# Kernel optimization log

Measured on AMD Instinct MI355X. Metric: run time of the kernel, lower is better.

The kernel has to match this reference:

```python
import math
import jax, jax.numpy as jnp
from jax import lax

D_MODEL = 1024
BATCH = 8
SEQ = 4096
DEPTH = 2

CTX_LEN = 256
GRID_W = 64
N_HEADS = 8
QK_NOPE = 64
QK_ROPE = 32
V_DIM = 64
Q_LORA = 256
KV_LORA = 256
ROPE_THETA = 10000.0
Q_BLOCK = 128
ATTN_SCALE = 1.0 / math.sqrt(QK_NOPE + QK_ROPE)
CONV_WIDTH = 512
CONV_K = 3
S5_WIDTH = 512
S5_GROUP = 16
S5_GROUPS = S5_WIDTH // S5_GROUP
S5_STATE = 64
DT_MIN = 1e-3
DT_MAX = 1e-1
N_BRANCH = 3
D_FF = 4 * D_MODEL
EPS = 1e-6
OFF_Q = 0
OFF_KV = OFF_Q + Q_LORA
OFF_PE = OFF_KV + KV_LORA
OFF_CB = OFF_PE + QK_ROPE
OFF_CC = OFF_CB + CONV_WIDTH
OFF_CX = OFF_CC + CONV_WIDTH
OFF_S5 = OFF_CX + CONV_WIDTH
OFF_G = OFF_S5 + S5_WIDTH
IN_COLS = OFF_G + N_BRANCH * D_MODEL


def rms_norm(x, g):
    xf = x.astype(jnp.float32)
    y = xf * lax.rsqrt(jnp.mean(xf * xf, axis=-1, keepdims=True) + EPS)
    return (y * g.astype(jnp.float32)).astype(x.dtype)


def modulate(x, shift, scale):
    return x * (1 + scale) + shift


def squared_relu_mlp(x, w1, w2):
    return jnp.square(jax.nn.relu(x @ w1)) @ w2


def axial_rope_tables(n_tokens, dtype):
    rows = n_tokens // GRID_W
    row = jnp.repeat(jnp.arange(rows), GRID_W)
    col = jnp.tile(jnp.arange(GRID_W), rows)
    pos = jnp.stack([row, col], axis=-1).astype(jnp.float32)
    n_freq = QK_ROPE // 4
    inv = ROPE_THETA ** (-jnp.arange(n_freq, dtype=jnp.float32) / n_freq)
    ang = pos[:, :, None, None] * inv[None, None, None, :]
    ang = jnp.broadcast_to(ang, (n_tokens, 2, 2, n_freq)).reshape(n_tokens, QK_ROPE)
    return jnp.cos(ang).astype(dtype), jnp.sin(ang).astype(dtype)


def apply_rope(x, cos, sin):
    xr = x.reshape(x.shape[:-1] + (2, 2, QK_ROPE // 4))
    rot = jnp.concatenate([-xr[..., 1:, :], xr[..., :1, :]], axis=-2).reshape(x.shape)
    return x * cos + rot * sin


def mla_queries(z_q, q_norm, w_uq, rope):
    b, n, _ = z_q.shape
    q = (rms_norm(z_q, q_norm) @ w_uq).reshape(b, n, N_HEADS, QK_NOPE + QK_ROPE).transpose(0, 2, 1, 3)
    q_nope, q_pe = q[..., :QK_NOPE], q[..., QK_NOPE:]
    if rope is not None:
        q_pe = apply_rope(q_pe, rope[0], rope[1])
    return jnp.concatenate([q_nope, q_pe], axis=-1)


def mla_keys_values(z_kv, z_pe, kv_norm, w_ukv, rope):
    b, n, _ = z_kv.shape
    kv = (rms_norm(z_kv, kv_norm) @ w_ukv).reshape(b, n, N_HEADS, QK_NOPE + V_DIM).transpose(0, 2, 1, 3)
    k_nope, v = kv[..., :QK_NOPE], kv[..., QK_NOPE:]
    k_pe = z_pe[:, None]
    if rope is not None:
        k_pe = apply_rope(k_pe, rope[0], rope[1])
    k = jnp.concatenate([k_nope, jnp.broadcast_to(k_pe, (b, N_HEADS, n, QK_ROPE))], axis=-1)
    return k, v


def softmax_attend(q, k, v):
    s = jnp.einsum('bhqd,bhkd->bhqk', q, k).astype(jnp.float32) * ATTN_SCALE
    p = jax.nn.softmax(s, axis=-1).astype(v.dtype)
    return jnp.einsum('bhqk,bhkd->bhqd', p, v)


def blocked_attend(q, k, v):
    b, h, n, dk = q.shape
    nb = n // Q_BLOCK
    qb = q.reshape(b, h, nb, Q_BLOCK, dk).transpose(2, 0, 1, 3, 4)
    ob = lax.map(lambda qi: softmax_attend(qi, k, v), qb)
    return ob.transpose(1, 2, 0, 3, 4).reshape(b, h, n, V_DIM)


def merge_heads(o):
    b, h, n, d = o.shape
    return o.transpose(0, 2, 1, 3).reshape(b, n, h * d)


def short_conv(z_b, z_c, z_x, conv_w, conv_w_out):
    u = z_c * z_x
    n = u.shape[1]
    pad = CONV_K // 2
    up = jnp.pad(u, ((0, 0), (pad, pad), (0, 0)))
    y = up[:, 0:n] * conv_w[0]
    for j in range(1, CONV_K):
        y = y + up[:, j:j + n] * conv_w[j]
    return (z_b * y) @ conv_w_out


def cmul(ar, ai, br, bi):
    return ar * br - ai * bi, ar * bi + ai * br


def s5_discretise(a_re, a_im, log_dt, b_re, b_im):
    dt = jnp.exp(log_dt.astype(jnp.float32))[:, None]
    a_re = a_re.astype(jnp.float32)
    a_im = a_im.astype(jnp.float32)
    mag = jnp.exp(dt * a_re)
    ab_re, ab_im = mag * jnp.cos(dt * a_im), mag * jnp.sin(dt * a_im)
    den = a_re * a_re + a_im * a_im
    nr, ni = ab_re - 1.0, ab_im
    f_re = (nr * a_re + ni * a_im) / den
    f_im = (ni * a_re - nr * a_im) / den
    bb_re, bb_im = cmul(f_re[..., None], f_im[..., None], b_re.astype(jnp.float32), b_im.astype(jnp.float32))
    return ab_re, ab_im, bb_re, bb_im


def diag_scan(ab_re, ab_im, b_re, b_im):
    n = b_re.shape[1]
    a_re = jnp.broadcast_to(ab_re, (1, n) + ab_re.shape)
    a_im = jnp.broadcast_to(ab_im, (1, n) + ab_im.shape)

    def combine(e1, e2):
        a1r, a1i, b1r, b1i = e1
        a2r, a2i, b2r, b2i = e2
        ar, ai = cmul(a2r, a2i, a1r, a1i)
        br, bi = cmul(a2r, a2i, b1r, b1i)
        return ar, ai, br + b2r, bi + b2i

    _, _, s_re, s_im = lax.associative_scan(combine, (a_re, a_im, b_re, b_im), axis=1)
    return s_re, s_im


def s5_direction(u_c, u_l, a_re, a_im, log_dt, b_re, b_im, c_re, c_im, reverse, need_ctx_out):
    ab_re, ab_im, bb_re, bb_im = s5_discretise(a_re, a_im, log_dt, b_re, b_im)
    c_re = c_re.astype(jnp.float32)
    c_im = c_im.astype(jnp.float32)

    def flip(t):
        return t[:, ::-1] if reverse else t

    def drive(u):
        return jnp.einsum('blgc,gpc->blgp', u, bb_re), jnp.einsum('blgc,gpc->blgp', u, bb_im)

    def readout(s_re, s_im):
        return jnp.einsum('gcp,blgp->blgc', c_re, s_re) - jnp.einsum('gcp,blgp->blgc', c_im, s_im)

    bc_re, bc_im = drive(flip(u_c))
    sc_re, sc_im = diag_scan(ab_re, ab_im, bc_re, bc_im)
    i_re, i_im = cmul(ab_re, ab_im, sc_re[:, -1], sc_im[:, -1])
    bl_re, bl_im = drive(flip(u_l))
    bl_re = bl_re.at[:, 0].add(i_re)
    bl_im = bl_im.at[:, 0].add(i_im)
    sl_re, sl_im = diag_scan(ab_re, ab_im, bl_re, bl_im)
    y_l = flip(readout(sl_re, sl_im))
    y_c = flip(readout(sc_re, sc_im)) if need_ctx_out else None
    return y_l, y_c


def s5_branch(u_c, u_l, a_re, a_im, log_dt, b_re, b_im, c_re, c_im, s5_d, w_glu, need_ctx_out):
    dtype = u_l.dtype

    def groups(u):
        return u.astype(jnp.float32).reshape(u.shape[0], u.shape[1], S5_GROUPS, S5_GROUP)

    gc, gl = groups(u_c), groups(u_l)
    d = s5_d.astype(jnp.float32).reshape(S5_GROUPS, S5_GROUP)
    y_l = d * gl
    y_c = d * gc if need_ctx_out else None
    for direction in range(2):
        yl_d, yc_d = s5_direction(gc, gl, a_re[direction], a_im[direction], log_dt[direction],
                                  b_re[direction], b_im[direction], c_re[direction], c_im[direction],
                                  direction == 1, need_ctx_out)
        y_l = y_l + yl_d
        if need_ctx_out:
            y_c = y_c + yc_d

    def glu(y):
        z = jax.nn.gelu(y.reshape(y.shape[0], y.shape[1], S5_WIDTH)).astype(dtype) @ w_glu
        return z[..., :D_MODEL] * jax.nn.sigmoid(z[..., D_MODEL:])

    return glu(y_l), (glu(y_c) if need_ctx_out else None)


def gated_merge(z_gate, y_att, y_conv, y_s5, w_out):
    b, n, _ = z_gate.shape
    g = jax.nn.sigmoid(z_gate).reshape(b, n, N_BRANCH, D_MODEL)
    return (g[:, :, 0] * y_att + g[:, :, 1] * y_conv + g[:, :, 2] * y_s5) @ w_out


def token_mixers(xn, hn, w_in, q_norm, w_uq, kv_norm, w_ukv, w_o, conv_w, conv_w_out,
                 a_re, a_im, log_dt, b_re, b_im, c_re, c_im, s5_d, w_glu, w_out, rope, need_ctx_out):
    zx = xn @ w_in
    if need_ctx_out:
        zh = hn @ w_in
        zh_kvpe, zh_s5 = zh[..., OFF_KV:OFF_CB], zh[..., OFF_S5:OFF_G]
    else:
        zh_kvpe = hn @ w_in[:, OFF_KV:OFF_CB]
        zh_s5 = hn @ w_in[:, OFF_S5:OFF_G]
    k_c, v_c = mla_keys_values(zh_kvpe[..., :KV_LORA], zh_kvpe[..., KV_LORA:], kv_norm, w_ukv, None)
    k_x, v_x = mla_keys_values(zx[..., OFF_KV:OFF_PE], zx[..., OFF_PE:OFF_CB], kv_norm, w_ukv, rope)
    q_x = mla_queries(zx[..., OFF_Q:OFF_KV], q_norm, w_uq, rope)
    k_all = jnp.concatenate([k_c, k_x], axis=2)
    v_all = jnp.concatenate([v_c, v_x], axis=2)
    att_x = merge_heads(blocked_attend(q_x, k_all, v_all)) @ w_o
    conv_x = short_conv(zx[..., OFF_CB:OFF_CC], zx[..., OFF_CC:OFF_CX], zx[..., OFF_CX:OFF_S5], conv_w, conv_w_out)
    s5_x, s5_h = s5_branch(zh_s5, zx[..., OFF_S5:OFF_G], a_re, a_im, log_dt, b_re, b_im, c_re, c_im,
                           s5_d, w_glu, need_ctx_out)
    y_x = gated_merge(zx[..., OFF_G:], att_x, conv_x, s5_x, w_out)
    if not need_ctx_out:
        return y_x, None
    q_h = mla_queries(zh[..., OFF_Q:OFF_KV], q_norm, w_uq, None)
    att_h = merge_heads(softmax_attend(q_h, k_c, v_c)) @ w_o
    conv_h = short_conv(zh[..., OFF_CB:OFF_CC], zh[..., OFF_CC:OFF_CX], zh[..., OFF_CX:OFF_S5], conv_w, conv_w_out)
    y_h = gated_merge(zh[..., OFF_G:], att_h, conv_h, s5_h, w_out)
    return y_x, y_h


def setup_inputs(seed: int = 0) -> dict:
    key = jax.random.key(seed)
    ks = jax.random.split(key, 32)
    f32 = jnp.float32

    def nrm(k, shape, scale):
        return jax.random.normal(k, shape, f32) * scale

    def gain(k, shape):
        return 1.0 + 0.02 * jax.random.normal(k, shape, f32)

    n_idx = jnp.arange(S5_STATE, dtype=f32)
    s5_a_re = -0.5 + 0.01 * jax.random.normal(ks[14], (DEPTH, 2, S5_GROUPS, S5_STATE), f32)
    s5_a_im = math.pi * n_idx + 0.01 * jax.random.normal(ks[15], (DEPTH, 2, S5_GROUPS, S5_STATE), f32)
    s5_log_dt = jax.random.uniform(ks[16], (DEPTH, 2, S5_GROUPS), f32, math.log(DT_MIN), math.log(DT_MAX))
    return {
        'x': nrm(ks[0], (BATCH, SEQ, D_MODEL), 1.0),
        'c': nrm(ks[1], (BATCH, D_MODEL), 1.0),
        'ctx': nrm(ks[2], (BATCH, CTX_LEN, D_MODEL), 1.0),
        'c_ctx': nrm(ks[3], (D_MODEL,), 1.0),
# ... rest of the reference not shown
```

## Files before the change

kernel.hip:

```cpp
#include <hip/hip_runtime.h>
#include <hip/hip_cooperative_groups.h>
#include <stdint.h>
#include <cstdio>
namespace cg = cooperative_groups;

typedef unsigned short bf16_t;
typedef short bf16x8 __attribute__((ext_vector_type(8)));
typedef float f32x4 __attribute__((ext_vector_type(4)));
typedef unsigned u32x4 __attribute__((ext_vector_type(4)));
typedef unsigned u32x2 __attribute__((ext_vector_type(2)));
#define DEV __device__ __forceinline__

constexpr int MLAT = 32768, MCTX = 2048, MALL = 34816;
constexpr int LDZ = 2816, ZQ = 0, ZKV = 256, ZCB = 512, ZCC = 1024, ZCX = 1536, ZS5 = 2048, ZPE = 2560;
constexpr int ZCV = 0, ZAO = 512, ZS5A = 1024, ZMG = 1536;
constexpr int NKEY = 4352;
constexpr int NCH = 1088;
constexpr float EPSN = 1e-6f;

constexpr size_t OFF_MOD  = 0;
constexpr size_t OFF_ROPE = OFF_MOD + 2ull * 9 * 6144 * 4;
constexpr size_t OFF_KTAB = OFF_ROPE + 4096;
constexpr size_t OFF_XC   = OFF_KTAB + 32ull * 2 * 32 * 256 * 4;
constexpr size_t OFF_S    = OFF_XC + 2048ull * 1024 * 4;
constexpr size_t OFF_WIN  = OFF_S + (size_t)NCH * 8192 * 2;
constexpr size_t OFF_WUQ  = OFF_WIN + 5888ull * 1024 * 2;
constexpr size_t OFF_WUKV = OFF_WUQ + 768ull * 256 * 2;
constexpr size_t OFF_WO   = OFF_WUKV + 1024ull * 256 * 2;
constexpr size_t OFF_WC   = OFF_WO + 1024ull * 512 * 2;
constexpr size_t OFF_WGLU = OFF_WC + 1024ull * 512 * 2;
constexpr size_t OFF_WOUT = OFF_WGLU + 2048ull * 512 * 2;
constexpr size_t OFF_W1   = OFF_WOUT + 1024ull * 1024 * 2;
constexpr size_t OFF_W2   = OFF_W1 + 4096ull * 1024 * 2;
constexpr size_t OFF_MT   = OFF_W2 + 1024ull * 4096 * 2;
constexpr size_t OFF_ET   = OFF_MT + 32ull * 512 * 512 * 2;
constexpr size_t OFF_FT   = OFF_ET + 32ull * 512 * 256 * 2;
constexpr size_t OFF_XN   = OFF_FT + 32ull * 256 * 512 * 2;
constexpr size_t OFF_Z    = OFF_XN + (size_t)MALL * 1024 * 2;
constexpr size_t OFF_Q    = OFF_Z + (size_t)MALL * LDZ * 2;
constexpr size_t OFF_K    = OFF_Q + 64ull * NKEY * 96 * 2;
constexpr size_t OFF_VT   = OFF_K + 64ull * NKEY * 96 * 2;
constexpr size_t WS_NEED  = OFF_VT + 64ull * 64 * NKEY * 2;
constexpr size_t OFF_T    = OFF_Q;
constexpr size_t OFF_MG   = OFF_T + (size_t)MALL * 1024 * 2;
static_assert(OFF_MG + (size_t)MALL * 1024 * 2 <= WS_NEED, "merge temporaries overflow");
constexpr size_t OFF_BAR  = WS_NEED;
constexpr size_t BAR_BYTES = 3456 * 4;
constexpr size_t OFF_SSQ  = OFF_BAR + 16384;
constexpr size_t WS_TOTAL = OFF_SSQ + (size_t)MALL * 2 * 4;
static_assert((size_t)MALL * 4096 * 2 <= OFF_VT - OFF_Z, "H alias too big");

#ifdef DUP_PH
#define DUPN(ph) ((ph) == DUP_PH ? 1 : 0)
#else
#define DUPN(ph) 0
#endif
struct P {
  const float *x, *c, *ctx, *c_ctx, *ada_w, *ada_b, *norm_mix, *w_in, *q_norm, *w_uq, *kv_norm, *w_ukv, *w_o, *conv_w, *conv_w_out,
      *a_re, *a_im, *log_dt, *b_re, *b_im, *c_re, *c_im, *s5_d, *w_glu, *w_out, *norm_mlp, *w1, *w2, *norm_final;
  float* out; char* ws;
};

DEV int get_tid() { int t; asm volatile("v_mov_b32 %0, %1" : "=v"(t) : "v"((int)(threadIdx.x & 255))); return t; }
DEV int vbsel() { return __builtin_amdgcn_readfirstlane((int)(threadIdx.x >> 8)); }
DEV int vbid() { return (int)blockIdx.x * 2 + vbsel(); }
DEV int vgrid() { return (int)gridDim.x * 2; }
DEV int vboff() { return vbsel() * 81920; }
DEV int rounds_of(int total) { const int vg = vgrid(); int r = 0; for (int t = 0; t < total; t += vg) ++r; return r; }
typedef const __attribute__((address_space(4))) P* KP;
#if defined(__HIP_DEVICE_COMPILE__)
DEV P ldp(KP k) { asm volatile("" : "+s"(k)); return *k; }
#else
DEV P ldp(KP k) { return P{}; }
#endif
DEV unsigned pk_bf16(float lo, float hi) { unsigned r; asm("v_cvt_pk_bf16_f32 %0, %1, %2" : "=v"(r) : "v"(lo), "v"(hi)); return r; }
DEV float bflo(unsigned w) { return __uint_as_float(w << 16); }
DEV float bfhi(unsigned w) { return __uint_as_float(w & 0xffff0000u); }
DEV float sigm(float x) { return __builtin_amdgcn_rcpf(1.0f + __builtin_amdgcn_exp2f(x * -1.4426950408889634f)); }
DEV float wave_sum(float v) {
#pragma unroll
  for (int o = 32; o > 0; o >>= 1) v += __shfl_xor(v, o);
  return v;
// ... 157 lines not shown
      PG8_WAIT_V(8); PG8_WAIT_L(0); PG8_BAR; PG8_MMA(1, 0, At, B0); PG8_MMA(1, 1, At, B1); PG8_BAR; PG8_SCHED;
      PG8_LDB(B0, 1, 0); PG8_LDB(B1, 1, 1); PG8_SCHED; PG8_LDA(At, 1, 0); PG8_STAGE(PG8_SA(0, 1), a2 + hstepA, voffA);
      PG8_WAIT_V(8); PG8_WAIT_L(0); PG8_BAR; PG8_MMA(0, 0, At, B0); PG8_MMA(0, 1, At, B1); PG8_BAR; PG8_SCHED;
      PG8_LDA(At, 1, 1); PG8_STAGE(PG8_SB(1, 0), b3, voffB); PG8_STAGE(PG8_SB(1, 1), b3 + hstepB, voffB); PG8_STAGE(PG8_SA(1, 0), a3, voffA);
      PG8_WAIT_V(8); PG8_WAIT_L(0); PG8_BAR; PG8_MMA(1, 0, At, B0); PG8_MMA(1, 1, At, B1); PG8_BAR; PG8_SCHED;
    }
    if (wr == 0) PG8_BAR;
    E(acc, cur, wr, wc, fr, fq);
    if (!has_next) break;
#pragma unroll
    for (int a = 0; a < 2; ++a)
#pragma unroll
      for (int b = 0; b < 2; ++b)
#pragma unroll
        for (int m = 0; m < 4; ++m)
#pragma unroll
          for (int n = 0; n < 2; ++n) acc[a][b][m][n] = (f32x4){0.f, 0.f, 0.f, 0.f};
    cur = nxt; cA = nA; cB = nB; ++ui;
    if (wr == 1) PG8_BAR;
  }
  PG8_WAIT_V(0);
  PG8_BAR;
#undef PG8_SA
#undef PG8_SB
#undef PG8_STAGE
#undef PG8_LDA
#undef PG8_LDB
#undef PG8_MMA
#undef PG8_WAIT_V
#undef PG8_WAIT_L
#undef PG8_BAR
#undef PG8_SCHED
}
struct Job { const bf16_t* A; const bf16_t* Bt; long lda; int M, N, K, mode; bf16_t* O; long ldc; const bf16_t* T; const float* slat; const float* sctx; float* dlat; float* dctx; const float* modg;
             long segstride, pnstrideA; int rows; float* ssq; bf16_t* O2; };
struct EpiRT {
  static constexpr bool PERM = true;
  int mode; bf16_t* O; long ldc; const bf16_t* T; const float* slat; const float* sctx; float* dlat; float* dctx; const float* modg; int rows; float* ssq; bf16_t* O2;
  DEV void operator()(const f32x4 (&acc)[2][2][4][2], const Unit& u, int wr, int wc, int fr, int fq) const {
    const int row00 = u.pm * BM + wr * 64 + fr, col00 = u.pn * BM + wc * 32 + 8 * fq;
    if (mode == 5) {
      const bool lat = u.pm * BM < MLAT; const int bi = lat ? (u.pm * BM) >> 12 : 8;
      const float* sb = lat ? slat : sctx - (size_t)MLAT * 1024; float* db = lat ? dlat : dctx - (size_t)MLAT * 1024;
      f32x4 g[2][2];
#pragma unroll
      for (int bj = 0; bj < 2; ++bj) { const float* mg = modg + (size_t)bi * 6144 + col00 + bj * HALF; g[bj][0] = *(const f32x4*)mg; g[bj][1] = *(const f32x4*)(mg + 4); }
#pragma unroll
      for (int ai = 0; ai < 2; ++ai)
#pragma unroll
        for (int mp = 0; mp < 2; ++mp) {
          f32x4 x[4][2];
#pragma unroll
          for (int c = 0; c < 4; ++c) { const float* s = sb + (size_t)(row00 + ai * HALF + (2 * mp + (c >> 1)) * 16) * 1024 + col00 + (c & 1) * HALF; x[c][0] = *(const f32x4*)s; x[c][1] = *(const f32x4*)(s + 4); }
#pragma unroll
          for (int c = 0; c < 4; ++c) { float* d = db + (size_t)(row00 + ai * HALF + (2 * mp + (c >> 1)) * 16) * 1024 + col00 + (c & 1) * HALF;
            *(f32x4*)d = x[c][0] + g[c & 1][0] * acc[ai][c & 1][2 * mp + (c >> 1)][0]; *(f32x4*)(d + 4) = x[c][1] + g[c & 1][1] * acc[ai][c & 1][2 * mp + (c >> 1)][1]; }
        }
      return;
    }
    if (mode >= 1 && mode <= 3) {
#pragma unroll
      for (int b0 = 0; b0 < 16; b0 += 6) {
          u32x4 tv[6], ov[6];
#pragma unroll
          for (int c = 0; c < 6; ++c) if (b0 + c < 16) {
            const int cc = b0 + c, ai = cc >> 3, m = (cc >> 1) & 3, bj = cc & 1;
            const size_t row = (size_t)(row00 + ai * HALF + m * 16); const int col = col00 + bj * HALF;
            if (mode >= 2) tv[c] = *(const u32x4*)(T + row * 1024 + col);
            if (mode != 2) ov[c] = *(const u32x4*)(O + row * ldc + col);
          }
#pragma unroll
          for (int c = 0; c < 6; ++c) if (b0 + c < 16) {
            const int cc = b0 + c, ai = cc >> 3, m = (cc >> 1) & 3, bj = cc & 1;
            const size_t row = (size_t)(row00 + ai * HALF + m * 16); const int col = col00 + bj * HALF;
            f32x4 v0 = acc[ai][bj][m][0], v1 = acc[ai][bj][m][1];
#pragma unroll
            for (int r = 0; r < 4; ++r) { v0[r] = sigm(v0[r]); v1[r] = sigm(v1[r]); }
            if (mode >= 2) { const u32x4 t = tv[c];
              v0[0] *= bflo(t.x); v0[1] *= bfhi(t.x); v0[2] *= bflo(t.y); v0[3] *= bfhi(t.y); v1[0] *= bflo(t.z); v1[1] *= bfhi(t.z); v1[2] *= bflo(t.w); v1[3] *= bfhi(t.w); }
            if (mode == 1) { const u32x4 o = ov[c];
              v0[0] *= bflo(o.x); v0[1] *= bfhi(o.x); v0[2] *= bflo(o.y); v0[3] *= bfhi(o.y); v1[0] *= bflo(o.z); v1[1] *= bfhi(o.z); v1[2] *= bflo(o.w); v1[3] *= bfhi(o.w); }
            if (mode == 3) { const u32x4 o = ov[c];
              v0[0] += bflo(o.x); v0[1] += bfhi(o.x); v0[2] += bflo(o.y); v0[3] += bfhi(o.y); v1[0] += bflo(o.z); v1[1] += bfhi(o.z); v1[2] += bflo(o.w); v1[3] += bfhi(o.w); }
            *(u32x4*)(O + row * ldc + col) = (u32x4){pk_bf16(v0[0], v0[1]), pk_bf16(v0[2], v0[3]), pk_bf16(v1[0], v1[1]), pk_bf16(v1[2], v1[3])};
          }
        }
      return;
    }
    float rsv[2][4];
    if (mode >= 6) {
#pragma unroll
      for (int ai = 0; ai < 2; ++ai)
#pragma unroll
        for (int m = 0; m < 4; ++m) { const int row = row00 + ai * HALF + m * 16; rsv[ai][m] = row < rows ? ssq[(size_t)row * 2 + (mode - 6)] : 1.0f; }
#pragma unroll
      for (int ai = 0; ai < 2; ++ai)
#pragma unroll
        for (int m = 0; m < 4; ++m) rsv[ai][m] = rsqrtf(rsv[ai][m] * (1.0f / 256.0f) + EPSN);
    }
#pragma unroll
    for (int ai = 0; ai < 2; ++ai)
#pragma unroll
      for (int m = 0; m < 4; ++m) {
        const int row = row00 + ai * HALF + m * 16;
#pragma unroll
        for (int bj = 0; bj < 2; ++bj) {
          const int col = col00 + bj * HALF;
          f32x4 v0 = acc[ai][bj][m][0], v1 = acc[ai][bj][m][1];
          if (mode >= 6) {
            if (row < rows) {
              int bb, tok; const bool lat = row < MLAT;
              if (lat) { bb = row >> 12; tok = row & 4095; } else { const int cr = row - MLAT; bb = cr >> 8; tok = cr & 255; }
              if (mode == 6) {
                const float rs = rsv[ai][m] * (0.10206207261596577f * 1.4426950408889634f);
                const int h = col / 96, d = col - h * 96;
                v0 = v0 * rs; v1 = v1 * rs;
                if (d >= 64 && lat) {
                  const int pp = d - 64, a = pp >> 4, f0 = (pp & 15) >> 1, pos = a ? (tok & 63) : (tok >> 6);
                  const float pr = (float)pos * 0.15915494309189535f;
                  const float i0 = f0 ? 0.01f : 1.0f, i1 = f0 ? 0.0031622776601683794f : 0.31622776601683794f, i2 = f0 ? 0.001f : 0.1f, i3 = f0 ? 0.00031622776601683794f : 0.031622776601683794f;
                  const float2 c0 = make_float2(__builtin_amdgcn_cosf(pr * i0), __builtin_amdgcn_sinf(pr * i0)), c1 = make_float2(__builtin_amdgcn_cosf(pr * i1), __builtin_amdgcn_sinf(pr * i1));
                  const float2 c2 = make_float2(__builtin_amdgcn_cosf(pr * i2), __builtin_amdgcn_sinf(pr * i2)), c3 = make_float2(__builtin_amdgcn_cosf(pr * i3), __builtin_amdgcn_sinf(pr * i3));
                  const float t0 = v0[0] * c0.x - v0[1] * c0.y, t1 = v0[1] * c0.x + v0[0] * c0.y, t2 = v0[2] * c1.x - v0[3] * c1.y, t3 = v0[3] * c1.x + v0[2] * c1.y;
                  const float t4 = v1[0] * c2.x - v1[1] * c2.y, t5 = v1[1] * c2.x + v1[0] * c2.y, t6 = v1[2] * c3.x - v1[3] * c3.y, t7 = v1[3] * c3.x + v1[2] * c3.y;
                  v0 = (f32x4){t0, t1, t2, t3}; v1 = (f32x4){t4, t5, t6, t7};
                }
                const int qrow = lat ? tok : 4096 + tok;
                *(u32x4*)(O + ((size_t)(bb * 8 + h) * NKEY + qrow) * 96 + d) = (u32x4){pk_bf16(v0[0], v0[1]), pk_bf16(v0[2], v0[3]), pk_bf16(v1[0], v1[1]), pk_bf16(v1[2], v1[3])};
              } else {
                const float rs = rsv[ai][m];
                const int h = col >> 7, dd = col & 127, key = lat ? 256 + tok : tok;
                v0 = v0 * rs; v1 = v1 * rs;
                const unsigned w0 = pk_bf16(v0[0], v0[1]), w1 = pk_bf16(v0[2], v0[3]), w2 = pk_bf16(v1[0], v1[1]), w3 = pk_bf16(v1[2], v1[3]);
                if (dd < 64) {
                  *(u32x4*)(O + ((size_t)(bb * 8 + h) * NKEY + key) * 96 + dd) = (u32x4){w0, w1, w2, w3};
                } else {
                  const int tt = key & 31, pos = ((tt >> 2) & 3) * 8 + (tt >> 4) * 4 + (tt & 3);
                  bf16_t* vp = O2 + ((size_t)(bb * 8 + h) * 64 + (dd - 64)) * NKEY + (key & ~31) + pos;
                  vp[0] = (bf16_t)(w0 & 0xffff); vp[NKEY] = (bf16_t)(w0 >> 16); vp[2 * NKEY] = (bf16_t)(w1 & 0xffff); vp[3 * NKEY] = (bf16_t)(w1 >> 16);
                  vp[4 * NKEY] = (bf16_t)(w2 & 0xffff); vp[5 * NKEY] = (bf16_t)(w2 >> 16); vp[6 * NKEY] = (bf16_t)(w3 & 0xffff); vp[7 * NKEY] = (bf16_t)(w3 >> 16);
                }
              }
            }
          } else {
            if (mode == 4) {
#pragma unroll
              for (int r = 0; r < 4; ++r) { const float a = fmaxf(v0[r], 0.f), b = fmaxf(v1[r], 0.f); v0[r] = a * a; v1[r] = b * b; }
            }
            if (row < rows) *(u32x4*)(O + (size_t)row * ldc + col) = (u32x4){pk_bf16(v0[0], v0[1]), pk_bf16(v0[2], v0[3]), pk_bf16(v1[0], v1[1]), pk_bf16(v1[2], v1[3])};
          }
        }
        if (mode == 0 && ssq != nullptr && u.pn < 2) {
          float s = 0.f;
#pragma unroll
          for (int bj = 0; bj < 2; ++bj)
#pragma unroll
            for (int n = 0; n < 2; ++n) { const f32x4 v = acc[ai][bj][m][n]; s += v[0] * v[0] + v[1] * v[1] + v[2] * v[2] + v[3] * v[3]; }
          s += __shfl_xor(s, 16); s += __shfl_xor(s, 32);
          if (fq == 0) atomicAdd(ssq + (size_t)row * 2 + u.pn, s);
        }
      }
  }
};
}
DEV void run_job(char* smem_base, const pg8::Job& j) {
  pg8::Gemm g; g.A = j.A; g.Bt = j.Bt; g.lda = j.lda; g.M = j.M; g.N = j.N; g.K = j.K; g.segstride = j.segstride; g.pnstrideA = j.pnstrideA;
  pg8::StaticOrder S; S.init(j.M, j.N, (int)gridDim.x, (int)blockIdx.x);
  pg8::EpiRT E; E.mode = j.mode; E.O = j.O; E.ldc = j.ldc; E.T = j.T; E.slat = j.slat; E.sctx = j.sctx; E.dlat = j.dlat; E.dctx = j.dctx; E.modg = j.modg; E.rows = j.rows; E.ssq = j.ssq; E.O2 = j.O2;
  pg8::gemm_phase<pg8::EpiRT>((PG8_LAS unsigned char*)smem_base, g, S, E);
}

DEV void ph_ada(const P& p, char* smem) {
  const int tid = get_tid();
  float* mod = (float*)(p.ws + OFF_MOD);
  if (vbid() < 192) {
    smem += vboff();
    float* sc = (float*)smem;
    for (int i = tid; i < 9 * 1024; i += 256) { const int bi = i >> 10, k = i & 1023; const float v = bi < 8 ? p.c[bi * 1024 + k] : p.c_ctx[k]; sc[i] = v * sigm(v); }
    __syncthreads();
    float* red = (float*)(smem + 36864);
    for (int item = vbid(); item < 192; item += vgrid()) {
      const int l = item / 96, n0 = (item % 96) * 64, nn = tid & 63, kq = tid >> 6;
      float acc[9];
#pragma unroll
      for (int b = 0; b < 9; ++b) acc[b] = 0.f;
      const float* w = p.ada_w + (size_t)l * 1024 * 6144 + n0 + nn;
      for (int k = kq * 256; k < kq * 256 + 256; ++k) {
        const float wv = w[(size_t)k * 6144];
#pragma unroll
        for (int b = 0; b < 9; ++b) acc[b] += sc[b * 1024 + k] * wv;
      }
#pragma unroll
      for (int b = 0; b < 9; ++b) red[(kq * 9 + b) * 64 + nn] = acc[b];
      __syncthreads();
      for (int e = tid; e < 9 * 64; e += 256) {
        const int b = e >> 6, n = e & 63;
        const float v = red[(0 * 9 + b) * 64 + n] + red[(1 * 9 + b) * 64 + n] + red[(2 * 9 + b) * 64 + n] + red[(3 * 9 + b) * 64 + n];
        mod[((size_t)l * 9 + b) * 6144 + n0 + n] = v + p.ada_b[l * 6144 + n0 + n];
      }
      __syncthreads();
    }
// ... 158 lines not shown
    const size_t bi = ((size_t)gi * 64 + pp) * 16 + c2 * 2;
    const float2 v0 = cmulf(wf, cmulf(f, make_float2(p.b_re[bi], p.b_im[bi])));
    const float2 v1 = cmulf(wf, cmulf(f, make_float2(p.b_re[bi + 1], p.b_im[bi + 1])));
    fr[c2] = pk_bf16(v0.x, v1.x); fi[c2] = pk_bf16(v0.y, v1.y);
  }
  u32x4* r0 = (u32x4*)(Ft + (size_t)(dir * 128 + pp * 2) * 512 + t * 16);
  u32x4* r1 = (u32x4*)(Ft + (size_t)(dir * 128 + pp * 2 + 1) * 512 + t * 16);
  r0[0] = (u32x4){fr[0], fr[1], fr[2], fr[3]}; r0[1] = (u32x4){fr[4], fr[5], fr[6], fr[7]};
  r1[0] = (u32x4){fi[0], fi[1], fi[2], fi[3]}; r1[1] = (u32x4){fi[4], fi[5], fi[6], fi[7]};
}
DEV void mt_item(const P& p, int l, int it) {
  const int g = it >> 7, id = (it & 127) * 256 + get_tid();
  const int k8 = id & 63, n = id >> 6, ti = k8 >> 1, ci0 = (k8 & 1) * 8, to = n >> 4, co = n & 15;
  const float* ktab = (const float*)(p.ws + OFF_KTAB);
  float v[8];
  if (to != ti) {
    const int dir = to > ti ? 0 : 1, lag = to > ti ? to - ti : ti - to;
    const f32x4* s = (const f32x4*)(ktab + (((size_t)g * 2 + dir) * 32 + lag) * 256 + co * 16 + ci0);
    const f32x4 a = s[0], b = s[1];
    v[0] = a[0]; v[1] = a[1]; v[2] = a[2]; v[3] = a[3]; v[4] = b[0]; v[5] = b[1]; v[6] = b[2]; v[7] = b[3];
  } else {
    const f32x4* s0 = (const f32x4*)(ktab + (((size_t)g * 2 + 0) * 32) * 256 + co * 16 + ci0);
    const f32x4* s1 = (const f32x4*)(ktab + (((size_t)g * 2 + 1) * 32) * 256 + co * 16 + ci0);
    const f32x4 a = s0[0] + s1[0], b = s0[1] + s1[1];
    v[0] = a[0]; v[1] = a[1]; v[2] = a[2]; v[3] = a[3]; v[4] = b[0]; v[5] = b[1]; v[6] = b[2]; v[7] = b[3];
    const float dd = p.s5_d[l * 512 + g * 16 + co];
#pragma unroll
    for (int e = 0; e < 8; ++e) if (ci0 + e == co) v[e] += dd;
  }
  u32x4 w; w.x = pk_bf16(v[0], v[1]); w.y = pk_bf16(v[2], v[3]); w.z = pk_bf16(v[4], v[5]); w.w = pk_bf16(v[6], v[7]);
  *(u32x4*)((bf16_t*)(p.ws + OFF_MT) + ((size_t)g * 512 + n) * 512 + k8 * 8) = w;
}

DEV void norm_rows(const P& p, const float* lat, const float* ctxp, int nrows, const float* gain, const float* modl, int ishift, int iscale) {
  const int lane = get_tid() & 63, wid = get_tid() >> 6;
  bf16_t* XN = (bf16_t*)(p.ws + OFF_XN);
  for (int item = vbid(); item < nrows / 8; item += vgrid()) {
    const int row0 = item * 8 + wid * 2;
    f32x4 v[2][4]; float ss[2];
#pragma unroll
    for (int q = 0; q < 2; ++q) {
      const int row = row0 + q;
      const float* src = row < MLAT ? lat + (size_t)row * 1024 : ctxp + (size_t)(row - MLAT) * 1024;
#pragma unroll
      for (int i = 0; i < 4; ++i) v[q][i] = ((const f32x4*)src)[lane + 64 * i];
    }
#pragma unroll
    for (int q = 0; q < 2; ++q) {
      float s = 0.f;
#pragma unroll
      for (int i = 0; i < 4; ++i) s += v[q][i][0] * v[q][i][0] + v[q][i][1] * v[q][i][1] + v[q][i][2] * v[q][i][2] + v[q][i][3] * v[q][i][3];
      ss[q] = wave_sum(s);
    }
#pragma unroll
    for (int q = 0; q < 2; ++q) {
      const int row = row0 + q, bi = row < MLAT ? row >> 12 : 8;
      const float rstd = rsqrtf(ss[q] * (1.0f / 1024.0f) + EPSN);
      const float* msh = modl + ((size_t)bi * 6 + ishift) * 1024; const float* msc = modl + ((size_t)bi * 6 + iscale) * 1024;
#pragma unroll
      for (int i = 0; i < 4; ++i) {
        const int col = (lane + 64 * i) * 4;
        const f32x4 g = *(const f32x4*)(gain + col), sh = *(const f32x4*)(msh + col), sc = *(const f32x4*)(msc + col);
        const f32x4 y = v[q][i] * rstd * g * (sc + 1.0f) + sh;
        *(u32x2*)(XN + (size_t)row * 1024 + col) = (u32x2){pk_bf16(y[0], y[1]), pk_bf16(y[2], y[3])};
      }
    }
  }
}
DEV void ph_final(const P& p) {
  const int lane = get_tid() & 63, wid = get_tid() >> 6;
  for (int item = vbid(); item < MLAT / 8; item += vgrid()) {
    const int row0 = item * 8 + wid * 2;
    f32x4 v[2][4]; float ss[2];
#pragma unroll
    for (int q = 0; q < 2; ++q)
#pragma unroll
      for (int i = 0; i < 4; ++i) v[q][i] = ((const f32x4*)(p.out + (size_t)(row0 + q) * 1024))[lane + 64 * i];
#pragma unroll
    for (int q = 0; q < 2; ++q) {
      float s = 0.f;
#pragma unroll
      for (int i = 0; i < 4; ++i) s += v[q][i][0] * v[q][i][0] + v[q][i][1] * v[q][i][1] + v[q][i][2] * v[q][i][2] + v[q][i][3] * v[q][i][3];
      ss[q] = wave_sum(s);
    }
#pragma unroll
    for (int q = 0; q < 2; ++q) {
      const float rstd = rsqrtf(ss[q] * (1.0f / 1024.0f) + EPSN);
#pragma unroll
      for (int i = 0; i < 4; ++i) { const int col = (lane + 64 * i) * 4; const f32x4 g = *(const f32x4*)(p.norm_final + col); ((f32x4*)(p.out + (size_t)(row0 + q) * 1024))[lane + 64 * i] = v[q][i] * rstd * g; }
    }
  }
}

DEV void ph_prep(const P& p, int l, char* smem) {
  for (int r_ = 0, nr_ = rounds_of(N_CVT); r_ < nr_; ++r_) { int it = vbid() + r_ * vgrid(); it = it < N_CVT ? it : N_CVT - 1; cvt_item(p, l, it, smem); }
  for (int r_ = 0, nr_ = rounds_of(512); r_ < nr_; ++r_) { int it = vbid() + r_ * vgrid(); it = it < 512 ? it : 511; ktab_item(p, l, it, smem); }
  for (int it = vbid(); it < 512; it += vgrid()) ef_item(p, l, it);
  { float* ssq = (float*)(p.ws + OFF_SSQ); const int step = vgrid() * 256; int i = vbid() * 256 + get_tid();
#pragma unroll
    for (int e = 0; e < 4; ++e) { if (i < MALL * 2) ssq[i] = 0.f; i += step; } }
  const float* modl = (const float*)(p.ws + OFF_MOD) + (size_t)l * 9 * 6144;
  if (l == 0) norm_rows(p, p.x, p.ctx, MALL, p.norm_mix, modl, 0, 1);
  else norm_rows(p, p.out, (const float*)(p.ws + OFF_XC), MALL, p.norm_mix + 1024, modl, 0, 1);
}

DEV void ph_in(const P& p, int l, char* smem) {
  for (int it = vbid(); it < 4096; it += vgrid()) mt_item(p, l, it);
}

DEV void rms_rows(const bf16_t* zb, int row0, int rmax, float* srstd) {
  const int tid = get_tid(), r = tid >> 1, half = tid & 1;
  int row = row0 + r; row = row < rmax ? row : rmax - 1;
  const u32x4* q = (const u32x4*)(zb + (size_t)row * LDZ + half * 128);
  float ss = 0.f;
#pragma unroll 4
  for (int i = 0; i < 16; ++i) {
    const u32x4 w = q[i];
    ss += bflo(w.x) * bflo(w.x) + bfhi(w.x) * bfhi(w.x) + bflo(w.y) * bflo(w.y) + bfhi(w.y) * bfhi(w.y) + bflo(w.z) * bflo(w.z) + bfhi(w.z) * bfhi(w.z) + bflo(w.w) * bflo(w.w) + bfhi(w.w) * bfhi(w.w);
  }
  ss += __shfl_xor(ss, 1);
  if (!half) srstd[r] = rsqrtf(ss * (1.0f / 256.0f) + EPSN);
  __syncthreads();
}

DEV void ph_mid(const P& p, int l, bool need, char* smem) {
  const int tid = get_tid(), lane = tid & 63, wid = tid >> 6, wm = wid >> 1, wn = wid & 1, l15 = lane & 15, lq = lane >> 4;
  bf16_t* Z = (bf16_t*)(p.ws + OFF_Z);
  bf16_t* Qb = (bf16_t*)(p.ws + OFF_Q); bf16_t* Kb = (bf16_t*)(p.ws + OFF_K); bf16_t* Vt = (bf16_t*)(p.ws + OFF_VT);
  float* srstd = (float*)(smem + 65536) + (vboff() >> 2);
  const float2* rope = (const float2*)(p.ws + OFF_ROPE);
  for (int it = vbid(); it < MALL / 16; it += vgrid()) {
    const int row = it * 16 + (tid >> 4), e = tid & 15, a = e >> 3, f = e & 7;
    const bf16_t* zp = Z + (size_t)row * LDZ + ZPE + a * 16 + f;
    float x0 = __uint_as_float((unsigned)zp[0] << 16), x1 = __uint_as_float((unsigned)zp[8] << 16);
    int b, key;
    if (row < MLAT) {
// ... 203 lines not shown
    for (int r_ = 0, nr_ = rounds_of(32 * nmt * 4); r_ < nr_; ++r_) { int t = vbid() + r_ * vgrid(); t = t < (32 * nmt * 4) ? t : (32 * nmt * 4) - 1;
      const int g = t / (nmt * 4), mt = (t % (nmt * 4)) >> 2, nt = t & 3;
      f32x4 acc[4][4]; zero_acc<4>(acc);
      ASrc a; a.p = Z + ZS5 + g * 16; a.lda = 32 * LDZ; a.row0 = mt * 128; a.rmax = rmax; a.segshift = 4; a.segstride = LDZ;
      gemm_core<4, true>(acc, a, Mt + ((size_t)g * 512 + nt * 128) * 512, 512, 512, smem);
      gemm_core<4, true>(acc, asrc(S + g * 256, 8192, mt * 128, rmax), Et + ((size_t)g * 512 + nt * 128) * 256, 256, 256, smem);
#pragma unroll
      for (int i = 0; i < 4; ++i) {
        const int crow = mt * 128 + wm * 64 + i * 16 + l15;
        if (crow < rmax) {
#pragma unroll
          for (int j = 0; j < 4; ++j) {
            const int n = nt * 128 + wn * 64 + j * 16 + lq * 4, tt = n >> 4, c = n & 15;
            *(u32x2*)(Z + (size_t)(crow * 32 + tt) * LDZ + ZS5A + g * 16 + c) =
                (u32x2){pk_bf16(gelu_t(acc[i][j][0]), gelu_t(acc[i][j][1])), pk_bf16(gelu_t(acc[i][j][2]), gelu_t(acc[i][j][3]))};
          }
        }
      }
    }
  }
  for (int it = blockIdx.x; it < 1024; it += gridDim.x) {
    const int r = it >> 8, w = it & 255, xcd = w & 7, slot = w >> 3;
    const int bh = r * 16 + xcd * 2 + (slot >> 4), qb = slot & 15;
    attn_item(p, bh, qb * 256, 68, (bh >> 3) * 4096 + qb * 256, smem);
  }
  if (need) for (int it = blockIdx.x; it < 64; it += gridDim.x) attn_item(p, it, 4096, 4, MLAT + (it >> 3) * 256, smem);
}

DEV int n_jobs(int ph) { return ph == 2 ? 1 : ph == 3 ? 3 : ph == 6 ? 7 : (ph == 7 || ph == 9 || ph == 10) ? 1 : 0; }
DEV pg8::Job get_job(KP kp, int ph, int l, int j) {
  const P p = ldp(kp);
  const bool need = (l == 0); const int M = need ? MALL : MLAT;
  char* ws = p.ws;
  const bf16_t* Z = (const bf16_t*)(ws + OFF_Z); const bf16_t* XN = (const bf16_t*)(ws + OFF_XN);
  const bf16_t* Wg = (const bf16_t*)(ws + OFF_WIN) + (size_t)LDZ * 1024;
  bf16_t* T = (bf16_t*)(ws + OFF_T); bf16_t* MG = (bf16_t*)(ws + OFF_MG);
  float* xc = (float*)(ws + OFF_XC);
  pg8::Job b; b.lda = 1024; b.M = M; b.N = 1024; b.K = 1024; b.mode = 0; b.O = T; b.ldc = 1024; b.T = T; b.slat = p.out; b.sctx = xc; b.dlat = p.out; b.dctx = xc;
  b.modg = (const float*)(ws + OFF_MOD) + (size_t)l * 9 * 6144; b.A = XN; b.Bt = Wg;
  b.segstride = 0; b.pnstrideA = 0; b.rows = M; b.ssq = nullptr; b.O2 = nullptr;
  if (ph == 2) { b.M = MALL; b.rows = MALL; b.N = LDZ; b.Bt = (const bf16_t*)(ws + OFF_WIN); b.O = (bf16_t*)(ws + OFF_Z); b.ldc = LDZ; b.ssq = (float*)(ws + OFF_SSQ); }
  else if (ph == 3) {
    b.ssq = (float*)(ws + OFF_SSQ); b.K = 256; b.lda = LDZ; b.modg = (const float*)(ws + OFF_ROPE);
    if (j == 0) { b.A = Z + ZQ; b.Bt = (const bf16_t*)(ws + OFF_WUQ); b.N = 768; b.mode = 6; b.O = (bf16_t*)(ws + OFF_Q); }
    else if (j == 1) { b.A = Z + ZKV; b.Bt = (const bf16_t*)(ws + OFF_WUKV); b.M = MALL; b.rows = MALL; b.N = 1024; b.mode = 7; b.O = (bf16_t*)(ws + OFF_K); b.O2 = (bf16_t*)(ws + OFF_VT); }
    else { b.ssq = nullptr; b.A = Z + ZS5; b.lda = 32 * LDZ; b.segstride = LDZ; b.pnstrideA = 16; b.Bt = (const bf16_t*)(ws + OFF_FT); b.M = 1280; b.rows = NCH; b.N = 8192; b.K = 512; b.mode = 0; b.O = (bf16_t*)(ws + OFF_S); b.ldc = 8192; }
  }
  else if (ph == 6) {
    if (j == 0) { b.A = Z + ZAO; b.lda = LDZ; b.Bt = (const bf16_t*)(ws + OFF_WO); b.K = 512; }
    else if (j == 1) { b.mode = 2; b.O = MG; }
    else if (j == 2) { b.A = Z + ZCV; b.lda = LDZ; b.Bt = (const bf16_t*)(ws + OFF_WC); b.K = 512; }
    else if (j == 3) { b.mode = 3; b.O = MG; b.Bt = Wg + (size_t)1024 * 1024; }
    else if (j == 4) { b.A = Z + ZS5A; b.lda = LDZ; b.Bt = (const bf16_t*)(ws + OFF_WGLU); b.K = 512; }
    else if (j == 5) { b.A = Z + ZS5A; b.lda = LDZ; b.Bt = (const bf16_t*)(ws + OFF_WGLU) + (size_t)1024 * 512; b.K = 512; b.mode = 1; }
    else { b.mode = 3; b.O = MG; b.Bt = Wg + (size_t)2048 * 1024; }
  } else if (ph == 7) {
    b.A = MG; b.Bt = (const bf16_t*)(ws + OFF_WOUT); b.mode = 5; b.modg += 2 * 1024;
    if (l == 0) { b.slat = p.x; b.sctx = p.ctx; }
  } else if (ph == 9) { b.Bt = (const bf16_t*)(ws + OFF_W1); b.N = 4096; b.mode = 4; b.O = (bf16_t*)(ws + OFF_Z); b.ldc = 4096; }
  else { b.A = Z; b.lda = 4096; b.K = 4096; b.Bt = (const bf16_t*)(ws + OFF_W2); b.mode = 5; b.modg += 5 * 1024; }
  return b;
}

#define LAS __attribute__((address_space(3)))
#define XB_TMO      128
#define XB_XCNT(j)  (256  + 64 * (j))
#define XB_XSUB(j)  (1280 + 64 * (j))
#define XB_XGEN(j)  (2304 + 64 * (j))
#define XB_TOP      3328
#define XB_TOPGEN   3392
#define XCD_BAR_WORDS 3456
// ... 37 lines not shown
        __builtin_amdgcn_s_waitcnt(0);
        unsigned nloc = b.st[0], nx = b.st[1];
        if (nloc == 0u) { xcd_barrier_complete(bar, b.x, nloc, nx); b.st[0] = nloc; b.st[1] = nx; }
        const unsigned old = xb_add(&bar[XB_XSUB(b.x)], 1u);
        const unsigned gen = old / nloc;
        if (old + 1u == (gen + 1u) * nloc) {
            __builtin_amdgcn_fence(__ATOMIC_RELEASE, "agent");
            asm volatile("s_waitcnt vmcnt(0)" ::: "memory");
            const unsigned og = xb_add(&bar[XB_TOP], 1u);
            const unsigned tg = og / nx;
            if (og + 1u == (tg + 1u) * nx) xb_add(&bar[XB_TOPGEN], 1u);
            else XB_SPIN(xb_ld(&bar[XB_TOPGEN]) == tg, bar);
            __builtin_amdgcn_fence(__ATOMIC_ACQUIRE, "agent");
            xb_add(&bar[XB_XGEN(b.x)], 1u);
            asm volatile("s_waitcnt vmcnt(0)" ::: "memory");
        } else {
            XB_SPIN(xb_ld(&bar[XB_XGEN(b.x)]) == gen, bar);
            __builtin_amdgcn_fence(__ATOMIC_ACQUIRE, "agent");
            asm volatile("s_waitcnt vmcnt(0)" ::: "memory");
        }
    }
    __syncthreads();
}

DEV void run_phase(KP kp, int ph, int l, char* smem) {
  const bool need = (l == 0);
  switch (ph) {
    case 0: { const P p = ldp(kp); ph_ada(p, smem); } break;
    case 1: { const P p = ldp(kp); ph_prep(p, l, smem); } break;
    case 2: { const P p = ldp(kp); ph_in(p, l, smem); } break;
    case 3: { const P p = ldp(kp); ph_mid(p, l, need, smem); } break;
    case 4: { const P p = ldp(kp); ph_carry(p, l, need); } break;
    case 5: { const P p = ldp(kp); ph_attn(p, l, need, smem); } break;
    case 8: { const P p = ldp(kp); norm_rows(p, p.out, (const float*)(p.ws + OFF_XC), need ? MALL : MLAT, p.norm_mlp + l * 1024, (const float*)(p.ws + OFF_MOD) + (size_t)l * 9 * 6144, 3, 4); } break;
    case 11: { const P p = ldp(kp); ph_final(p); } break;
    default: break;
  }
}

__global__ void __launch_bounds__(512) mega(P p_unused) {
  __shared__ __attribute__((aligned(16))) char smem_all[163840];
  char* smem = smem_all;
  KP kp = (KP)__builtin_amdgcn_kernarg_segment_ptr();
  cg::grid_group grid = cg::this_grid();
  unsigned* xb_st = (unsigned*)(smem_all + 163824);
  if (threadIdx.x == 0) { xb_st[0] = 0u; xb_st[1] = 0u; }
  __syncthreads();
  unsigned* barw; { const P p0 = ldp(kp); barw = (unsigned*)(p0.ws + OFF_BAR); }
  const XcdBarrier XB = xcd_barrier_post(barw, (volatile LAS unsigned*)xb_st);
  run_phase(kp, 0, 0, smem);
  grid.sync();
  for (int l = 0; l < 2; ++l)
    for (int ph = 1; ph <= 10; ++ph) {
      for (int rep_ = 0; rep_ < 1 + DUPN(ph); ++rep_) {
        const int nj = n_jobs(ph);
        if (nj == 0 || ph == 2 || ph == 3) run_phase(kp, ph, l, smem);
        for (int j = 0; j < nj; ++j) { const pg8::Job jb = get_job(kp, ph, l, j); run_job(smem, jb); }
        xcd_barrier(XB);
      }
    }
  run_phase(kp, 11, 0, smem);
}

extern "C" void kernel_launch(void* const* d_in, const int* in_sizes, int n_in, void* d_out, int out_size, void* d_ws, size_t ws_size, hipStream_t stream) {
  static int grid_blocks = 0;
  if (!grid_blocks) {
    int dev = 0, cus = 0, per_cu = 0;
// ... 17 lines not shown
```

Baseline: 4.762 ms.

## Keep residual stream in bf16 and replace sum-of-squares atomics with per-wave slots

The residual stream is now carried in bf16 in the XN workspace instead of fp32 in the output buffer and a context buffer. The residual epilogues and the norm passes read and write bf16, and the normalised activations are staged in the output buffer instead. Separately, the row sum-of-squares used for the fused RMSNorm is written to four per-wave slots and summed on read, replacing atomicAdd. This roughly halves residual memory traffic and removes atomic contention, at the cost of bf16 rounding on the residual across layers, which may reduce accuracy.

```diff
diff --git a/kernel.hip b/kernel.hip
--- a/kernel.hip
+++ b/kernel.hip
@@ -47,7 +47,7 @@
 constexpr size_t OFF_BAR  = WS_NEED;
 constexpr size_t BAR_BYTES = 3456 * 4;
 constexpr size_t OFF_SSQ  = OFF_BAR + 16384;
-constexpr size_t WS_TOTAL = OFF_SSQ + (size_t)MALL * 2 * 4;
+constexpr size_t WS_TOTAL = OFF_SSQ + (size_t)MALL * 2 * 4 * 4;
 static_assert((size_t)MALL * 4096 * 2 <= OFF_VT - OFF_Z, "H alias too big");
 
 #ifdef DUP_PH
@@ -271,30 +271,51 @@
 #undef PG8_BAR
 #undef PG8_SCHED
 }
-struct Job { const bf16_t* A; const bf16_t* Bt; long lda; int M, N, K, mode; bf16_t* O; long ldc; const bf16_t* T; const float* slat; const float* sctx; float* dlat; float* dctx; const float* modg;
+struct Job { const bf16_t* A; const bf16_t* Bt; long lda; int M, N, K, mode; bf16_t* O; long ldc; const bf16_t* T; const float* slat; const float* sctx; bf16_t* xb; const float* modg;
              long segstride, pnstrideA; int rows; float* ssq; bf16_t* O2; };
 struct EpiRT {
   static constexpr bool PERM = true;
-  int mode; bf16_t* O; long ldc; const bf16_t* T; const float* slat; const float* sctx; float* dlat; float* dctx; const float* modg; int rows; float* ssq; bf16_t* O2;
+  int mode; bf16_t* O; long ldc; const bf16_t* T; const float* slat; const float* sctx; bf16_t* xb; const float* modg; int rows; float* ssq; bf16_t* O2;
   DEV void operator()(const f32x4 (&acc)[2][2][4][2], const Unit& u, int wr, int wc, int fr, int fq) const {
     const int row00 = u.pm * BM + wr * 64 + fr, col00 = u.pn * BM + wc * 32 + 8 * fq;
     if (mode == 5) {
       const bool lat = u.pm * BM < MLAT; const int bi = lat ? (u.pm * BM) >> 12 : 8;
-      const float* sb = lat ? slat : sctx - (size_t)MLAT * 1024; float* db = lat ? dlat : dctx - (size_t)MLAT * 1024;
       f32x4 g[2][2];
 #pragma unroll
       for (int bj = 0; bj < 2; ++bj) { const float* mg = modg + (size_t)bi * 6144 + col00 + bj * HALF; g[bj][0] = *(const f32x4*)mg; g[bj][1] = *(const f32x4*)(mg + 4); }
-#pragma unroll
-      for (int ai = 0; ai < 2; ++ai)
-#pragma unroll
-        for (int mp = 0; mp < 2; ++mp) {
-          f32x4 x[4][2];
-#pragma unroll
-          for (int c = 0; c < 4; ++c) { const float* s = sb + (size_t)(row00 + ai * HALF + (2 * mp + (c >> 1)) * 16) * 1024 + col00 + (c & 1) * HALF; x[c][0] = *(const f32x4*)s; x[c][1] = *(const f32x4*)(s + 4); }
-#pragma unroll
-          for (int c = 0; c < 4; ++c) { float* d = db + (size_t)(row00 + ai * HALF + (2 * mp + (c >> 1)) * 16) * 1024 + col00 + (c & 1) * HALF;
-            *(f32x4*)d = x[c][0] + g[c & 1][0] * acc[ai][c & 1][2 * mp + (c >> 1)][0]; *(f32x4*)(d + 4) = x[c][1] + g[c & 1][1] * acc[ai][c & 1][2 * mp + (c >> 1)][1]; }
-        }
+      if (slat != nullptr) {
+        const float* sb = lat ? slat : sctx - (size_t)MLAT * 1024;
+#pragma unroll
+        for (int ai = 0; ai < 2; ++ai)
+#pragma unroll
+          for (int mp = 0; mp < 2; ++mp) {
+            f32x4 x[4][2];
+#pragma unroll
+            for (int c = 0; c < 4; ++c) { const float* s = sb + (size_t)(row00 + ai * HALF + (2 * mp + (c >> 1)) * 16) * 1024 + col00 + (c & 1) * HALF; x[c][0] = *(const f32x4*)s; x[c][1] = *(const f32x4*)(s + 4); }
+#pragma unroll
+            for (int c = 0; c < 4; ++c) {
+              const f32x4 y0 = x[c][0] + g[c & 1][0] * acc[ai][c & 1][2 * mp + (c >> 1)][0], y1 = x[c][1] + g[c & 1][1] * acc[ai][c & 1][2 * mp + (c >> 1)][1];
+              *(u32x4*)(xb + (size_t)(row00 + ai * HALF + (2 * mp + (c >> 1)) * 16) * 1024 + col00 + (c & 1) * HALF) = (u32x4){pk_bf16(y0[0], y0[1]), pk_bf16(y0[2], y0[3]), pk_bf16(y1[0], y1[1]), pk_bf16(y1[2], y1[3])};
+            }
+          }
+      } else {
+#pragma unroll
+        for (int ai = 0; ai < 2; ++ai)
+#pragma unroll
+          for (int mp = 0; mp < 2; ++mp) {
+            u32x4 x[4];
+#pragma unroll
+            for (int c = 0; c < 4; ++c) x[c] = *(const u32x4*)(xb + (size_t)(row00 + ai * HALF + (2 * mp + (c >> 1)) * 16) * 1024 + col00 + (c & 1) * HALF);
+#pragma unroll
+            for (int c = 0; c < 4; ++c) {
+              const f32x4 a0 = acc[ai][c & 1][2 * mp + (c >> 1)][0], a1 = acc[ai][c & 1][2 * mp + (c >> 1)][1], g0 = g[c & 1][0], g1 = g[c & 1][1];
+              const u32x4 w = x[c];
+              *(u32x4*)(xb + (size_t)(row00 + ai * HALF + (2 * mp + (c >> 1)) * 16) * 1024 + col00 + (c & 1) * HALF) =
+                  (u32x4){pk_bf16(bflo(w.x) + g0[0] * a0[0], bfhi(w.x) + g0[1] * a0[1]), pk_bf16(bflo(w.y) + g0[2] * a0[2], bfhi(w.y) + g0[3] * a0[3]),
+                          pk_bf16(bflo(w.z) + g1[0] * a1[0], bfhi(w.z) + g1[1] * a1[1]), pk_bf16(bflo(w.w) + g1[2] * a1[2], bfhi(w.w) + g1[3] * a1[3])};
+            }
+          }
+      }
       return;
     }
     if (mode >= 1 && mode <= 3) {
@@ -331,7 +352,7 @@
 #pragma unroll
       for (int ai = 0; ai < 2; ++ai)
 #pragma unroll
-        for (int m = 0; m < 4; ++m) { const int row = row00 + ai * HALF + m * 16; rsv[ai][m] = row < rows ? ssq[(size_t)row * 2 + (mode - 6)] : 1.0f; }
+        for (int m = 0; m < 4; ++m) { const int row = row00 + ai * HALF + m * 16; f32x4 q4 = (f32x4){0.25f, 0.25f, 0.25f, 0.25f}; if (row < rows) q4 = *(const f32x4*)(ssq + ((size_t)row * 2 + (mode - 6)) * 4); rsv[ai][m] = (q4[0] + q4[1]) + (q4[2] + q4[3]); }
 #pragma unroll
       for (int ai = 0; ai < 2; ++ai)
 #pragma unroll
@@ -396,7 +417,7 @@
 #pragma unroll
             for (int n = 0; n < 2; ++n) { const f32x4 v = acc[ai][bj][m][n]; s += v[0] * v[0] + v[1] * v[1] + v[2] * v[2] + v[3] * v[3]; }
           s += __shfl_xor(s, 16); s += __shfl_xor(s, 32);
-          if (fq == 0) atomicAdd(ssq + (size_t)row * 2 + u.pn, s);
+          if (fq == 0) ssq[((size_t)row * 2 + u.pn) * 4 + wc] = s;
         }
       }
   }
@@ -405,7 +426,7 @@
 DEV void run_job(char* smem_base, const pg8::Job& j) {
   pg8::Gemm g; g.A = j.A; g.Bt = j.Bt; g.lda = j.lda; g.M = j.M; g.N = j.N; g.K = j.K; g.segstride = j.segstride; g.pnstrideA = j.pnstrideA;
   pg8::StaticOrder S; S.init(j.M, j.N, (int)gridDim.x, (int)blockIdx.x);
-  pg8::EpiRT E; E.mode = j.mode; E.O = j.O; E.ldc = j.ldc; E.T = j.T; E.slat = j.slat; E.sctx = j.sctx; E.dlat = j.dlat; E.dctx = j.dctx; E.modg = j.modg; E.rows = j.rows; E.ssq = j.ssq; E.O2 = j.O2;
+  pg8::EpiRT E; E.mode = j.mode; E.O = j.O; E.ldc = j.ldc; E.T = j.T; E.slat = j.slat; E.sctx = j.sctx; E.xb = j.xb; E.modg = j.modg; E.rows = j.rows; E.ssq = j.ssq; E.O2 = j.O2;
   pg8::gemm_phase<pg8::EpiRT>((PG8_LAS unsigned char*)smem_base, g, S, E);
 }
 
@@ -630,18 +651,23 @@
   *(u32x4*)((bf16_t*)(p.ws + OFF_MT) + ((size_t)g * 512 + n) * 512 + k8 * 8) = w;
 }
 
-DEV void norm_rows(const P& p, const float* lat, const float* ctxp, int nrows, const float* gain, const float* modl, int ishift, int iscale) {
+DEV void norm_rows(const P& p, const float* lat, const float* ctxp, const bf16_t* xb, int nrows, const float* gain, const float* modl, int ishift, int iscale) {
   const int lane = get_tid() & 63, wid = get_tid() >> 6;
-  bf16_t* XN = (bf16_t*)(p.ws + OFF_XN);
+  bf16_t* XN = (bf16_t*)p.out;
   for (int item = vbid(); item < nrows / 8; item += vgrid()) {
     const int row0 = item * 8 + wid * 2;
     f32x4 v[2][4]; float ss[2];
 #pragma unroll
     for (int q = 0; q < 2; ++q) {
       const int row = row0 + q;
-      const float* src = row < MLAT ? lat + (size_t)row * 1024 : ctxp + (size_t)(row - MLAT) * 1024;
-#pragma unroll
-      for (int i = 0; i < 4; ++i) v[q][i] = ((const f32x4*)src)[lane + 64 * i];
+      if (xb != nullptr) {
+#pragma unroll
+        for (int i = 0; i < 4; ++i) { const u32x2 w = ((const u32x2*)(xb + (size_t)row * 1024))[lane + 64 * i]; v[q][i] = (f32x4){bflo(w.x), bfhi(w.x), bflo(w.y), bfhi(w.y)}; }
+      } else {
+        const float* src = row < MLAT ? lat + (size_t)row * 1024 : ctxp + (size_t)(row - MLAT) * 1024;
+#pragma unroll
+        for (int i = 0; i < 4; ++i) v[q][i] = ((const f32x4*)src)[lane + 64 * i];
+      }
     }
 #pragma unroll
     for (int q = 0; q < 2; ++q) {
@@ -673,7 +699,7 @@
 #pragma unroll
     for (int q = 0; q < 2; ++q)
 #pragma unroll
-      for (int i = 0; i < 4; ++i) v[q][i] = ((const f32x4*)(p.out + (size_t)(row0 + q) * 1024))[lane + 64 * i];
+      for (int i = 0; i < 4; ++i) { const u32x2 w = ((const u32x2*)((const bf16_t*)(p.ws + OFF_XN) + (size_t)(row0 + q) * 1024))[lane + 64 * i]; v[q][i] = (f32x4){bflo(w.x), bfhi(w.x), bflo(w.y), bfhi(w.y)}; }
 #pragma unroll
     for (int q = 0; q < 2; ++q) {
       float s = 0.f;
@@ -698,8 +724,8 @@
 #pragma unroll
     for (int e = 0; e < 4; ++e) { if (i < MALL * 2) ssq[i] = 0.f; i += step; } }
   const float* modl = (const float*)(p.ws + OFF_MOD) + (size_t)l * 9 * 6144;
-  if (l == 0) norm_rows(p, p.x, p.ctx, MALL, p.norm_mix, modl, 0, 1);
-  else norm_rows(p, p.out, (const float*)(p.ws + OFF_XC), MALL, p.norm_mix + 1024, modl, 0, 1);
+  if (l == 0) norm_rows(p, p.x, p.ctx, nullptr, MALL, p.norm_mix, modl, 0, 1);
+  else norm_rows(p, nullptr, nullptr, (const bf16_t*)(p.ws + OFF_XN), MALL, p.norm_mix + 1024, modl, 0, 1);
 }
 
 DEV void ph_in(const P& p, int l, char* smem) {
@@ -969,11 +995,10 @@
   const P p = ldp(kp);
   const bool need = (l == 0); const int M = need ? MALL : MLAT;
   char* ws = p.ws;
-  const bf16_t* Z = (const bf16_t*)(ws + OFF_Z); const bf16_t* XN = (const bf16_t*)(ws + OFF_XN);
+  const bf16_t* Z = (const bf16_t*)(ws + OFF_Z); const bf16_t* XN = (const bf16_t*)p.out;
   const bf16_t* Wg = (const bf16_t*)(ws + OFF_WIN) + (size_t)LDZ * 1024;
   bf16_t* T = (bf16_t*)(ws + OFF_T); bf16_t* MG = (bf16_t*)(ws + OFF_MG);
-  float* xc = (float*)(ws + OFF_XC);
-  pg8::Job b; b.lda = 1024; b.M = M; b.N = 1024; b.K = 1024; b.mode = 0; b.O = T; b.ldc = 1024; b.T = T; b.slat = p.out; b.sctx = xc; b.dlat = p.out; b.dctx = xc;
+  pg8::Job b; b.lda = 1024; b.M = M; b.N = 1024; b.K = 1024; b.mode = 0; b.O = T; b.ldc = 1024; b.T = T; b.slat = nullptr; b.sctx = nullptr; b.xb = (bf16_t*)(ws + OFF_XN);
   b.modg = (const float*)(ws + OFF_MOD) + (size_t)l * 9 * 6144; b.A = XN; b.Bt = Wg;
   b.segstride = 0; b.pnstrideA = 0; b.rows = M; b.ssq = nullptr; b.O2 = nullptr;
   if (ph == 2) { b.M = MALL; b.rows = MALL; b.N = LDZ; b.Bt = (const bf16_t*)(ws + OFF_WIN); b.O = (bf16_t*)(ws + OFF_Z); b.ldc = LDZ; b.ssq = (float*)(ws + OFF_SSQ); }
@@ -1077,7 +1102,7 @@
     case 3: { const P p = ldp(kp); ph_mid(p, l, need, smem); } break;
     case 4: { const P p = ldp(kp); ph_carry(p, l, need); } break;
     case 5: { const P p = ldp(kp); ph_attn(p, l, need, smem); } break;
-    case 8: { const P p = ldp(kp); norm_rows(p, p.out, (const float*)(p.ws + OFF_XC), need ? MALL : MLAT, p.norm_mlp + l * 1024, (const float*)(p.ws + OFF_MOD) + (size_t)l * 9 * 6144, 3, 4); } break;
+    case 8: { const P p = ldp(kp); norm_rows(p, nullptr, nullptr, (const bf16_t*)(p.ws + OFF_XN), need ? MALL : MLAT, p.norm_mlp + l * 1024, (const float*)(p.ws + OFF_MOD) + (size_t)l * 9 * 6144, 3, 4); } break;
     case 11: { const P p = ldp(kp); ph_final(p); } break;
     default: break;
   }
```

Result: faster. 4.622 ms (-2.9%).
